# Performance work log

Measured on AMD Instinct MI355X. Metric: run time of the kernel, lower is better.

Reference implementation:

```python
import math
import jax, jax.numpy as jnp
from jax import lax
import numpy as np


D_MODEL = 1024
BATCH = 2
SEQ = 8192
DEPTH = 4

GRID_W = 64
CTX_LEN = 256
EPS = 1e-6

DN_H = 4
DN_DK = 128
DN_DV = 128
SHORT_CONV = 3
GLA_H = 4
GLA_DK = 64
GLA_DV = 128
GLA_RANK = 16
GLA_TAU = 16.0
CHUNK = 64
REC_SIZES = (DN_H * DN_DK, DN_H * DN_DK, DN_H * DN_DV, DN_H * DN_DV, 2 * DN_H, 2 * DN_H,
             GLA_H * GLA_DK, GLA_H * GLA_DK, GLA_H * GLA_DV, GLA_H * GLA_DV, 2 * GLA_RANK)
REC_IN = sum(REC_SIZES)
REC_MIX = DN_H * DN_DV + GLA_H * GLA_DV

ATT_H = 8
ATT_KVH = 2
ATT_G = ATT_H // ATT_KVH
ATT_HD = 128
ATT_QKV = (ATT_H + 2 * ATT_KVH) * ATT_HD
Q_BLOCK = 128
ROPE_THETA = 10000.0
ROPE_PAIRS = ATT_HD // 4

D_FF = 2816
FFN_CONV = 3


def _rms(x):
    xf = x.astype(jnp.float32)
    return (xf * lax.rsqrt(jnp.mean(xf * xf, axis=-1, keepdims=True) + EPS)).astype(x.dtype)


def _l2n(x):
    return x * lax.rsqrt(jnp.sum(x * x, axis=-1, keepdims=True) + EPS)


def _modulate(h, shift, scale):
    return h * (1.0 + scale) + shift


def _ada(cond, w, b):
    m = (jax.nn.silu(cond) @ w + b)[:, None, :]
    return jnp.split(m, 6, axis=-1)


def _dwconv(x, w):
    K = w.shape[0]
    p = K // 2
    T = x.shape[1]
    xp = jnp.pad(x, ((0, 0), (p, p), (0, 0)))
    out = xp[:, 0:T] * w[0]
    for i in range(1, K):
        out = out + xp[:, i:i + T] * w[i]
    return out


def _heads(a, n_heads):
    B, T, _ = a.shape
    return jnp.swapaxes(a.reshape(B, T, n_heads, -1), 1, 2)


def _tokens(a):
    B, H, T, hd = a.shape
    return jnp.swapaxes(a, 1, 2).reshape(B, T, H * hd)


def _identity(a):
    return a


def _reverse(a):
    return jnp.flip(a, axis=2)


def _delta_chunked(q, k, v, g, beta, s0):
    B, H, T, _ = q.shape
    dv = v.shape[-1]
    n = T // CHUNK
    q, k, v = (a.reshape(B, H, n, CHUNK, a.shape[-1]) for a in (q, k, v))
    g, beta = (a.reshape(B, H, n, CHUNK) for a in (g, beta))
    G = jnp.cumsum(g, axis=-1)
    incl = jnp.tril(jnp.ones((CHUNK, CHUNK), bool))
    decay = jnp.exp(jnp.where(incl, G[..., :, None] - G[..., None, :], -jnp.inf))
    kb = k * beta[..., None]
    A = jnp.tril(jnp.einsum('bhnid,bhnjd->bhnij', kb, k) * decay, -1)
    eye = jnp.eye(CHUNK, dtype=q.dtype)
    tinv = lax.linalg.triangular_solve(eye + A, jnp.broadcast_to(eye, A.shape),
                                       left_side=True, lower=True, unit_diagonal=True)
    u = tinv @ (v * beta[..., None])
    w = tinv @ (kb * jnp.exp(G)[..., None])
    intra = jnp.einsum('bhnid,bhnjd->bhnij', q, k) * decay
    q_dec = q * jnp.exp(G)[..., None]
    k_dec = k * jnp.exp(G[..., -1:] - G)[..., None]
    g_last = jnp.exp(G[..., -1])

    def step(S, xs):
        qd, kd, w_c, u_c, a_c, gl = xs
        v_new = u_c - w_c @ S
        o = qd @ S + a_c @ v_new
        return S * gl[..., None, None] + jnp.swapaxes(kd, -1, -2) @ v_new, o

    xs = tuple(jnp.moveaxis(a, 2, 0) for a in (q_dec, k_dec, w, u, intra, g_last))
    S, o = lax.scan(step, s0, xs)
    return jnp.moveaxis(o, 0, 2).reshape(B, H, T, dv), S


def _gla_chunked(q, k, v, log_a, s0):
    B, H, T, _ = q.shape
    dv = v.shape[-1]
    n = T // CHUNK
    q, k, v, log_a = (a.reshape(B, H, n, CHUNK, a.shape[-1]) for a in (q, k, v, log_a))
    b = jnp.cumsum(log_a, axis=3)
    b_mid = b[:, :, :, CHUNK // 2:CHUNK // 2 + 1]
    att = jnp.tril(jnp.einsum('bhnid,bhnjd->bhnij', q * jnp.exp(b - b_mid), k * jnp.exp(b_mid - b)))
    o_intra = att @ v
    q_inter = q * jnp.exp(b)
    k_state = k * jnp.exp(b[..., -1:, :] - b)
    a_last = jnp.exp(b[..., -1, :])

    def step(S, xs):
        qd, kd, vc, al = xs
        o = qd @ S
        return S * al[..., :, None] + jnp.swapaxes(kd, -1, -2) @ vc, o

    xs = tuple(jnp.moveaxis(a, 2, 0) for a in (q_inter, k_state, v, a_last))
    S, o_inter = lax.scan(step, s0, xs)
    o = o_intra + jnp.moveaxis(o_inter, 0, 2)
    return o.reshape(B, H, T, dv), S


def _bidir_scan(scan_fn, shared_c, dir_c, shared_l, dir_l, state_shape):
    out_c = 0.0
    out_l = 0.0
    for d in range(2):
        f = _identity if d == 0 else _reverse
        args_c = [f(a) for a in shared_c] + [f(a[d]) for a in dir_c]
        args_l = [f(a) for a in shared_l] + [f(a[d]) for a in dir_l]
        o_c, s_c = scan_fn(*args_c, jnp.zeros(state_shape, jnp.float32))
        o_l, _ = scan_fn(*args_l, s_c)
        out_c = out_c + f(o_c)
        out_l = out_l + f(o_l)
    return out_c, out_l


def _recurrent_mixer(h_c, h_l, w_in, conv_w, a_log, dt_bias, dn_norm, gla_w2, gla_b2, gla_norm, w_out):
    offs = np.cumsum(REC_SIZES)[:-1].tolist()
    f32 = jnp.float32

    def prep(h):
        B, T, _ = h.shape
        dq, dk, dv, dz, da, db, gq, gk, gv, gr, gg = jnp.split(h @ w_in, offs, axis=-1)
        qkv = jax.nn.silu(_dwconv(jnp.concatenate([dq, dk, dv], axis=-1), conv_w)).astype(f32)
        dq, dk, dv = jnp.split(qkv, [DN_H * DN_DK, 2 * DN_H * DN_DK], axis=-1)
        dq = _l2n(_heads(dq, DN_H)) * DN_DK ** -0.5
        dk = _l2n(_heads(dk, DN_H))
        dv = _heads(dv, DN_H)
        g = -jnp.exp(a_log) * jax.nn.softplus(da.astype(f32).reshape(B, T, 2, DN_H) + dt_bias)
        beta = jax.nn.sigmoid(db.astype(f32).reshape(B, T, 2, DN_H))
        g = jnp.transpose(g, (2, 0, 3, 1))
        beta = jnp.transpose(beta, (2, 0, 3, 1))
        gq = _heads(gq.astype(f32), GLA_H) * GLA_DK ** -0.5
        gk = _heads(gk.astype(f32), GLA_H)
        gv = _heads(gv.astype(f32), GLA_H)
        la = jnp.einsum('btdr,drk->dbtk', gg.astype(f32).reshape(B, T, 2, GLA_RANK), gla_w2) + gla_b2[:, None, None, :]
        la = jax.nn.log_sigmoid(la) / GLA_TAU
        la = jnp.transpose(la.reshape(2, B, T, GLA_H, GLA_DK), (0, 1, 3, 2, 4))
        return (dq, dk, dv), (g, beta), (gq, gk, gv), (la,), _heads(dz, DN_H), _heads(gr, GLA_H)

    dn_sc, dn_dc, gla_sc, gla_dc, z_c, r_c = prep(h_c)
    dn_sl, dn_dl, gla_sl, gla_dl, z_l, r_l = prep(h_l)
    B = h_l.shape[0]
    dn_c, dn_l = _bidir_scan(_delta_chunked, dn_sc, dn_dc, dn_sl, dn_dl, (B, DN_H, DN_DK, DN_DV))
    gla_c, gla_l = _bidir_scan(_gla_chunked, gla_sc, gla_dc, gla_sl, gla_dl, (B, GLA_H, GLA_DK, GLA_DV))

    def merge(dn, gla, z, r, dtype):
        dn = _rms(dn) * dn_norm * jax.nn.silu(z)
        gla = _rms(gla) * gla_norm * jax.nn.silu(r)
        return jnp.concatenate([_tokens(dn), _tokens(gla)], axis=-1).astype(dtype) @ w_out

    return merge(dn_c, gla_c, z_c, r_c, h_c.dtype), merge(dn_l, gla_l, z_l, r_l, h_l.dtype)


def _rope_half(x, ang):
    x1, x2 = jnp.split(x.astype(jnp.float32), 2, axis=-1)
    cos = jnp.cos(ang)[:, None, :]
    sin = jnp.sin(ang)[:, None, :]
    return jnp.concatenate([x1 * cos - x2 * sin, x1 * sin + x2 * cos], axis=-1)


def _rope2d(x, ang_row, ang_col):
    xr, xc = jnp.split(x, 2, axis=-1)
    return jnp.concatenate([_rope_half(xr, ang_row), _rope_half(xc, ang_col)], axis=-1).astype(x.dtype)


def _attend(q, k, v):
    s = jnp.einsum('bqkgd,bskd->bkgqs', q.astype(jnp.float32), k.astype(jnp.float32)) * ATT_HD ** -0.5
    p = jax.nn.softmax(s, axis=-1)
    return jnp.einsum('bkgqs,bskd->bqkgd', p.astype(v.dtype), v)


def _attention_mixer(h_c, h_l, w_qkv, q_norm, k_norm, w_out, ang_row, ang_col, need_ctx):
    def prep(h, rotary):
        B, T, _ = h.shape
        q, k, v = jnp.split(h @ w_qkv, [ATT_H * ATT_HD, (ATT_H + ATT_KVH) * ATT_HD], axis=-1)
        q = _rms(q.reshape(B, T, ATT_H, ATT_HD)) * q_norm
        k = _rms(k.reshape(B, T, ATT_KVH, ATT_HD)) * k_norm
        if rotary:
            q = _rope2d(q, ang_row, ang_col)
            k = _rope2d(k, ang_row, ang_col)
        return q.reshape(B, T, ATT_KVH, ATT_G, ATT_HD), k, v.reshape(B, T, ATT_KVH, ATT_HD)

    qc, kc, vc = prep(h_c, False)
    ql, kl, vl = prep(h_l, True)
    keys = jnp.concatenate([kc, kl], axis=1)
    vals = jnp.concatenate([vc, vl], axis=1)
    B, T, _ = h_l.shape
    nb = T // Q_BLOCK
    qb = jnp.moveaxis(ql.reshape(B, nb, Q_BLOCK, ATT_KVH, ATT_G, ATT_HD), 1, 0)
    ol = lax.map(lambda qblk: _attend(qblk, keys, vals), qb)
    ol = jnp.moveaxis(ol, 0, 1).reshape(B, T, ATT_H * ATT_HD) @ w_out
    if need_ctx:
        oc = _attend(qc, kc, vc).reshape(B, h_c.shape[1], ATT_H * ATT_HD) @ w_out
    else:
        oc = None
    return oc, ol


def _conv_ffn(h, w_up, conv_w, w_down):
    gate, val = jnp.split(h @ w_up, 2, axis=-1)
    gate = _dwconv(gate, conv_w)
    return (jax.nn.silu(gate) * val) @ w_down


def setup_inputs(seed: int = 0) -> dict:
    key = jax.random.key(seed)
    ks = iter(jax.random.split(key, 32))
    f32 = jnp.float32

    def nrm(shape, scale):
        return jax.random.normal(next(ks), shape, f32) * scale

    def gain(shape):
        return 1.0 + nrm(shape, 0.02)

    NE = (DEPTH + 1) // 2
    NO = DEPTH // 2
    dt = jnp.exp(jax.random.uniform(next(ks), (NE, 2, DN_H), f32, math.log(1e-3), math.log(1e-1)))
    return {
        'x': nrm((BATCH, SEQ, D_MODEL), 1.0),
        'c': nrm((BATCH, D_MODEL), 1.0),
        'ctx': nrm((BATCH, CTX_LEN, D_MODEL), 1.0),
        'c_ctx': nrm((D_MODEL,), 1.0),
        'mod_w': nrm((DEPTH, D_MODEL, 6 * D_MODEL), 0.5 * D_MODEL ** -0.5),
        'mod_b': nrm((DEPTH, 6 * D_MODEL), 0.02),
        'rec_w_in': nrm((NE, D_MODEL, REC_IN), D_MODEL ** -0.5),
        'rec_conv': nrm((NE, SHORT_CONV, 2 * DN_H * DN_DK + DN_H * DN_DV), 0.5),
        'dn_a_log': jnp.log(jax.random.uniform(next(ks), (NE, 2, DN_H), f32, 1.0, 16.0)),
        'dn_dt_bias': dt + jnp.log(-jnp.expm1(-dt)),
        'dn_norm': gain((NE, DN_DV)),
        'gla_w2': nrm((NE, 2, GLA_RANK, GLA_H * GLA_DK), GLA_RANK ** -0.5),
        'gla_b2': nrm((NE, 2, GLA_H * GLA_DK), 0.1),
        'gla_norm': gain((NE, GLA_DV)),
        'rec_w_out': nrm((NE, REC_MIX, D_MODEL), REC_MIX ** -0.5),
        'att_w_qkv': nrm((NO, D_MODEL, ATT_QKV), D_MODEL ** -0.5),
        'att_q_norm': gain((NO, ATT_HD)),
        'att_k_norm': gain((NO, ATT_HD)),
        'att_w_out': nrm((NO, ATT_H * ATT_HD, D_MODEL), (ATT_H * ATT_HD) ** -0.5),
        'ffn_w_up': nrm((DEPTH, D_MODEL, 2 * D_FF), D_MODEL ** -0.5),
        'ffn_conv': nrm((DEPTH, FFN_CONV, D_FF), 0.5),
        'ffn_w_down': nrm((DEPTH, D_FF, D_MODEL), D_FF ** -0.5),
        'final_norm': gain((D_MODEL,)),
    }


def reference(x, c, ctx, c_ctx, mod_w, mod_b, rec_w_in, rec_conv, dn_a_log, dn_dt_bias, dn_norm,
              gla_w2, gla_b2, gla_norm, rec_w_out, att_w_qkv, att_q_norm, att_k_norm, att_w_out,
              ffn_w_up, ffn_conv, ffn_w_down, final_norm):
# ... rest of the reference not shown
```

## Files before the change

### kernel.hip

```cpp
#include <hip/hip_runtime.h>
#include <hip/hip_cooperative_groups.h>
#include <cstdio>
#include <cstdint>
namespace cg = cooperative_groups;

#ifndef MK_COOP
#define MK_COOP 1
#endif

typedef unsigned short bf16_t;
typedef short bf16x8 __attribute__((ext_vector_type(8)));
typedef short s16x4 __attribute__((ext_vector_type(4)));
typedef float f32x16 __attribute__((ext_vector_type(16)));
typedef float f32x8 __attribute__((ext_vector_type(8)));
typedef float f32x4 __attribute__((ext_vector_type(4)));
typedef unsigned u32x4 __attribute__((ext_vector_type(4)));
#define DI __device__ __forceinline__
#define LBAR() do { asm volatile("s_waitcnt lgkmcnt(0)" ::: "memory"); __builtin_amdgcn_s_barrier(); asm volatile("" ::: "memory"); } while (0)
#define MFMA32(a, b, c) __builtin_amdgcn_mfma_f32_32x32x16_bf16((a), (b), (c), 0, 0, 0)

constexpr int DM = 1024, TB = 8448, CTXL = 256, LAT = 8192, MROWS = 2 * TB;
constexpr int NCH = 132;
constexpr int DFF = 2816;
constexpr int NREC = 3840;
// ... 120 lines not shown
            XB_SPIN(xb_ld(&bar[XB_XGEN(b.x)]) == gen, bar);
            __builtin_amdgcn_fence(__ATOMIC_ACQUIRE, "agent");
            asm volatile("s_waitcnt vmcnt(0)" ::: "memory");
        }
    }
    __syncthreads();
}

__device__ __forceinline__ void ph_init(const P& p, char* lds) {
  const int tid = TIDX();
  float* sc = (float*)lds;
  float* red = sc + 3072;
  for (int i = tid; i < 3072; i += 512) { const int r = i >> 10, k = i & 1023; const float v = r < 2 ? p.c[r * 1024 + k] : p.c_ctx[k]; sc[i] = siluf(v); }
  __syncthreads();
  float* mods = (float*)(p.ws + OFF_MODS);
  for (int job = BIDX(); job < 192; job += GDIM()) {
    const int col = job * 128 + (tid & 127), kq = tid >> 7;
    const int L = col / 6144, cl = col - L * 6144;
    const float* w = p.mod_w + ((size_t)L * 1024 + kq * 256) * 6144 + cl;
    float a0 = 0.f, a1 = 0.f, a2 = 0.f;
#pragma unroll 8
    for (int k = 0; k < 256; ++k) { const float wv = w[(size_t)k * 6144]; const int kk = kq * 256 + k; a0 += sc[kk] * wv; a1 += sc[1024 + kk] * wv; a2 += sc[2048 + kk] * wv; }
    red[(kq * 3 + 0) * 128 + (tid & 127)] = a0; red[(kq * 3 + 1) * 128 + (tid & 127)] = a1; red[(kq * 3 + 2) * 128 + (tid & 127)] = a2;
    __syncthreads();
    if (tid < 384) { const int r = tid >> 7, cc = tid & 127; const int c2 = job * 128 + cc; const int L2 = c2 / 6144, cl2 = c2 - L2 * 6144;
      const float s = red[(0 * 3 + r) * 128 + cc] + red[(1 * 3 + r) * 128 + cc] + red[(2 * 3 + r) * 128 + cc] + red[(3 * 3 + r) * 128 + cc] + p.mod_b[L2 * 6144 + cl2];
      mods[((size_t)L2 * 3 + r) * 6144 + cl2] = s; }
    __syncthreads();
  }
  f32x4* xr = (f32x4*)(p.ws + OFF_XRES);
  for (size_t i = (size_t)BIDX() * 512 + tid; i < (size_t)MROWS * 256; i += (size_t)GDIM() * 512) {
    const int R = (int)(i >> 8), c4 = (int)(i & 255); const int b = R >= TB ? 1 : 0, pp = R - b * TB;
    const float* src = pp < CTXL ? p.ctx + ((size_t)b * CTXL + pp) * 1024 : p.x + ((size_t)b * LAT + (pp - CTXL)) * 1024;
    xr[i] = *(const f32x4*)(src + c4 * 4);
  }
}

DI int rec_src_col(int n) { if (n < 2048) return n; if (n < 3584) return n + 16; if (n < 3600) return 2048 + (n - 3584); if (n < 3632) return n; return -1; }
__device__ __forceinline__ void cvt_weight(const float* __restrict__ W, bf16_t* __restrict__ Wt, int K, int Nsrc, int Npad, bool perm, int skipb) {
  const size_t items = (size_t)Npad * (K >> 3);
  const int bid = BIDX() - skipb, nb = GDIM() - skipb;
  if (bid < 0) return;
  for (size_t it = (size_t)bid * 512 + TIDX(); it < items; it += (size_t)nb * 512) {
    const int n = (int)(it % Npad), kb = (int)(it / Npad);
    const int s = perm ? rec_src_col(n) : n;
    float v[8];
#pragma unroll
    for (int j = 0; j < 8; ++j) v[j] = s >= 0 ? W[(size_t)(kb * 8 + j) * Nsrc + s] : 0.f;
    u32x4 w = {cvtpk(v[0], v[1]), cvtpk(v[2], v[3]), cvtpk(v[4], v[5]), cvtpk(v[6], v[7])};
    *(u32x4*)(Wt + (size_t)n * K + kb * 8) = w;
  }
}

__device__ __forceinline__ void ph_norm(const P& p, int L, int which) {
  const int tid = TIDX(), wid = tid >> 6, lane = tid & 63, l16 = lane & 15, sub = lane >> 4;
  const float* xr = (const float*)(p.ws + OFF_XRES);
  bf16_t* hb = (bf16_t*)(p.ws + OFF_HBF);
  const float* mods = (const float*)(p.ws + OFF_MODS) + (size_t)L * 3 * 6144;
  for (int R4 = (BIDX() * 8 + wid) * 4; R4 < MROWS; R4 += GDIM() * 32) {
    const int R = R4 + sub;
    const float* row = xr + (size_t)R * 1024 + l16 * 4;
    f32x4 v[16]; float ss = 0.f;
#pragma unroll
    for (int i = 0; i < 16; ++i) v[i] = *(const f32x4*)(row + i * 64);
#pragma unroll
    for (int i = 0; i < 16; ++i) ss += v[i][0] * v[i][0] + v[i][1] * v[i][1] + v[i][2] * v[i][2] + v[i][3] * v[i][3];
    ss += __shfl_xor(ss, 1); ss += __shfl_xor(ss, 2); ss += __shfl_xor(ss, 4); ss += __shfl_xor(ss, 8);
    const float rs = rsqrtf(ss * (1.f / 1024.f) + EPSF);
    const float* mr = mods + (size_t)modrow_of(R) * 6144 + which * 3072 + l16 * 4;
    bf16_t* dst = hb + (size_t)R * 1024 + l16 * 4;
#pragma unroll
    for (int i = 0; i < 16; ++i) { const f32x4 sh = *(const f32x4*)(mr + i * 64), scl = *(const f32x4*)(mr + 1024 + i * 64);
      float o[4];
#pragma unroll
      for (int j = 0; j < 4; ++j) o[j] = v[i][j] * rs * (1.f + scl[j]) + sh[j];
      uint2 w; w.x = cvtpk(o[0], o[1]); w.y = cvtpk(o[2], o[3]);
      *(uint2*)(dst + i * 64) = w; }
  }
}

struct EpiRec { bf16_t* P1; bf16_t* P2; float* SM;
  DI void operator()(int row, int col, float v) const {
    if (col < 1536) P1[(size_t)row * 1536 + col] = f2bf(v);
    else if (col < 3584) P2[(size_t)row * 2048 + (col - 1536)] = f2bf(v);
    else { const int lc = col - 3584; if (lc < 48) SM[(size_t)row * 64 + lc] = v; } } };
struct EpiBf { bf16_t* O; int ldc;
  DI void operator()(int row, int col, float v) const { O[(size_t)row * ldc + col] = f2bf(v); } };
struct EpiRes { float* X; const float* gate;
  DI void operator()(int row, int col, float v) const { float* q = X + (size_t)row * 1024 + col; *q = *q + gate[(size_t)modrow_of(row) * 6144 + col] * v; } };

template <class Epi>
__device__ __forceinline__ void gemm_phase(char* lds, const bf16_t* __restrict__ A, int lda, const bf16_t* __restrict__ Bt, int K, int nN, const Epi epi, bool skipctx = false) {
  const int tid = TIDX(), wid = tid >> 6, lane = tid & 63, r32 = lane & 31, hi = lane >> 5;
  const int wm = wid >> 1, wn = wid & 1;
  const int nk = K >> 6;
  constexpr int RS = 144, ASZ = 256 * RS, BSZ = 128 * RS, STG = ASZ + BSZ;
  const int ntiles = (skipctx ? 64 : MROWS / 256) * nN;
  const int srow = tid >> 3, spc = tid & 7;
  for (int t = BIDX(); t < ntiles; t += GDIM()) {
    int pm = t / nN; const int pn = t - pm * nN; if (skipctx) pm = pm + 1 + (pm >= 32 ? 1 : 0);
    const bf16_t* Ab = A + (size_t)(pm * 256 + srow) * lda + spc * 8;
    const bf16_t* Bb = Bt + (size_t)(pn * 128 + srow) * K + spc * 8;
    f32x16 acc00 = {}, acc01 = {}, acc10 = {}, acc11 = {};
    bf16x8 ra0, ra1, ra2, ra3, rb0, rb1;
#define GLOAD(kt) do { const int ko = (kt) * 64; ra0 = *(const bf16x8*)(Ab + ko); ra1 = *(const bf16x8*)(Ab + (size_t)64 * lda + ko); ra2 = *(const bf16x8*)(Ab + (size_t)128 * lda + ko); \
    ra3 = *(const bf16x8*)(Ab + (size_t)192 * lda + ko); rb0 = *(const bf16x8*)(Bb + ko); rb1 = *(const bf16x8*)(Bb + (size_t)64 * K + ko); } while (0)
#define SWRITE(buf) do { char* sb = lds + (buf) * STG + srow * RS + spc * 16; *(bf16x8*)(sb) = ra0; *(bf16x8*)(sb + 64 * RS) = ra1; *(bf16x8*)(sb + 128 * RS) = ra2; *(bf16x8*)(sb + 192 * RS) = ra3; \
    *(bf16x8*)(sb + ASZ) = rb0; *(bf16x8*)(sb + ASZ + 64 * RS) = rb1; } while (0)
    GLOAD(0); SWRITE(0); __syncthreads();
    for (int kt = 0; kt < nk; ++kt) {
      const int cur = kt & 1;
      if (kt + 1 < nk) GLOAD(kt + 1);
// ... 107 lines not shown
            PG8_WAIT_V(8); PG8_WAIT_L(0); PG8_BAR; PG8_MMA(1, 0, At, B0); PG8_MMA(1, 1, At, B1); PG8_BAR; PG8_SCHED;
            PG8_LDB(B0, 1, 0); PG8_LDB(B1, 1, 1); PG8_SCHED; PG8_LDA(At, 1, 0); PG8_STAGE(PG8_SA(0, 1), a2 + hstepA, voffA);
            PG8_WAIT_V(8); PG8_WAIT_L(0); PG8_BAR; PG8_MMA(0, 0, At, B0); PG8_MMA(0, 1, At, B1); PG8_BAR; PG8_SCHED;
            PG8_LDA(At, 1, 1); PG8_STAGE(PG8_SB(1, 0), b3, voffB); PG8_STAGE(PG8_SB(1, 1), b3 + hstep, voffB); PG8_STAGE(PG8_SA(1, 0), a3, voffA);
            PG8_WAIT_V(8); PG8_WAIT_L(0); PG8_BAR; PG8_MMA(1, 0, At, B0); PG8_MMA(1, 1, At, B1); PG8_BAR; PG8_SCHED;
            } else {
            PG8_LDB(B0, 0, 0); PG8_SCHED; PG8_LDA(At, 0, 0); PG8_STAGE(PG8_SA(1, 1), a1 + hstepA, voffA);
            PG8_WAIT_L(8); PG8_BAR; PG8_WAIT_L(0); PG8_MMA(0, 0, At, B0); PG8_BAR; PG8_SCHED;
            PG8_LDB(B1, 0, 1); PG8_STAGE(PG8_SB(0, 0), b2, voffB);
            PG8_BAR; PG8_WAIT_L(0); PG8_MMA(0, 1, At, B1); PG8_BAR;
            PG8_LDA(At, 0, 1); PG8_STAGE(PG8_SA(0, 0), a2, voffA);
            PG8_BAR; PG8_WAIT_L(0); PG8_MMA(1, 0, At, B0); PG8_BAR; PG8_SCHED;
            PG8_STAGE(PG8_SB(0, 1), b2 + hstep, voffB);
            PG8_WAIT_V(6); PG8_BAR; PG8_MMA(1, 1, At, B1); PG8_BAR;
            PG8_LDB(B0, 1, 0); PG8_SCHED; PG8_LDA(At, 1, 0); PG8_STAGE(PG8_SA(0, 1), a2 + hstepA, voffA);
            PG8_WAIT_L(8); PG8_BAR; PG8_WAIT_L(0); PG8_MMA(0, 0, At, B0); PG8_BAR; PG8_SCHED;
            PG8_LDB(B1, 1, 1); PG8_STAGE(PG8_SB(1, 0), b3, voffB);
            PG8_BAR; PG8_WAIT_L(0); PG8_MMA(0, 1, At, B1); PG8_BAR;
            PG8_LDA(At, 1, 1); PG8_STAGE(PG8_SA(1, 0), a3, voffA);
            PG8_BAR; PG8_WAIT_L(0); PG8_MMA(1, 0, At, B0); PG8_BAR; PG8_SCHED;
            PG8_STAGE(PG8_SB(1, 1), b3 + hstep, voffB);
            PG8_WAIT_V(6); PG8_BAR; PG8_MMA(1, 1, At, B1); PG8_BAR;
            }
        }
        if constexpr (ALIGN_EPI) { if (wr == 0) PG8_BAR; }
        if constexpr (!Epi::AFTER_DRAIN) { E(acc, cur, wr, wc, fr, fq); S.done(cur); }
        if (!has_next) break;
#pragma unroll
        for (int a = 0; a < 2; ++a)
#pragma unroll
            for (int b = 0; b < 2; ++b)
#pragma unroll
                for (int m = 0; m < 4; ++m)
#pragma unroll
                    for (int n = 0; n < 2; ++n) acc[a][b][m][n] = (f32x4){0.f, 0.f, 0.f, 0.f};
        cur = nxt; cA = nA; cB = nB; ++ui;
        if constexpr (ALIGN_EPI) { if (wr == 1) PG8_BAR; }
    }
    PG8_WAIT_V(0);
    if constexpr (!ALIGN_EPI) { if (wr == 0) PG8_BAR; }
    PG8_BAR;
    if constexpr (Epi::AFTER_DRAIN) { E.fused(acc, cur, wr, wc, fr, fq, lds, wid, lane); S.done(cur); }
#undef PG8_SA
#undef PG8_SB
#undef PG8_STAGE
#undef PG8_LDA
#undef PG8_LDB
#undef PG8_MMA
#undef PG8_WAIT_V
#undef PG8_WAIT_L
#undef PG8_BAR
#undef PG8_SCHED
}
struct SchedX { StaticOrder so; bool skip;
  __device__ __forceinline__ bool next(int i, Unit& u) const { if (!so.next(i, u)) return false; if (skip) u.pm = u.pm + 1 + (u.pm >= 32 ? 1 : 0); return true; }
  __device__ __forceinline__ void a_ready(const Unit&) const {}
  __device__ __forceinline__ void done(const Unit&) const {} };
}
struct EpiRec8 { static constexpr bool PERM = false, AFTER_DRAIN = false; bf16_t* P1; bf16_t* P2; float* SM;
  DI void operator()(const f32x4 (&acc)[2][2][4][2], const pg8::Unit& u, int wr, int wc, int fr, int fq) const {
#pragma unroll
    for (int ai = 0; ai < 2; ++ai)
#pragma unroll
      for (int m = 0; m < 4; ++m) { const size_t row = (size_t)u.pm * 256 + ai * 128 + wr * 64 + m * 16 + fr;
#pragma unroll
        for (int bj = 0; bj < 2; ++bj)
#pragma unroll
          for (int n = 0; n < 2; ++n) { const int col = u.pn * 256 + bj * 128 + wc * 32 + n * 16 + fq * 4; const f32x4 v = acc[ai][bj][m][n];
            if (u.pn < 6) { uint2 w; w.x = cvtpk(v[0], v[1]); w.y = cvtpk(v[2], v[3]); *(uint2*)(P1 + row * 1536 + col) = w; }
            else if (u.pn < 14) { uint2 w; w.x = cvtpk(v[0], v[1]); w.y = cvtpk(v[2], v[3]); *(uint2*)(P2 + row * 2048 + (col - 1536)) = w; }
            else { const int lc = col - 3584; if (lc < 48) *(f32x4*)(SM + row * 64 + lc) = v; } } } } };
struct EpiBf8 { static constexpr bool PERM = false, AFTER_DRAIN = false; bf16_t* O; int ldc;
  DI void operator()(const f32x4 (&acc)[2][2][4][2], const pg8::Unit& u, int wr, int wc, int fr, int fq) const {
#pragma unroll
    for (int ai = 0; ai < 2; ++ai)
#pragma unroll
      for (int m = 0; m < 4; ++m) { const size_t row = (size_t)u.pm * 256 + ai * 128 + wr * 64 + m * 16 + fr;
#pragma unroll
        for (int bj = 0; bj < 2; ++bj)
#pragma unroll
          for (int n = 0; n < 2; ++n) { const int col = u.pn * 256 + bj * 128 + wc * 32 + n * 16 + fq * 4; const f32x4 v = acc[ai][bj][m][n];
            uint2 w; w.x = cvtpk(v[0], v[1]); w.y = cvtpk(v[2], v[3]); *(uint2*)(O + row * ldc + col) = w; } } } };
struct EpiRes8 { static constexpr bool PERM = false, AFTER_DRAIN = false; float* X; const float* gate;
  DI void operator()(const f32x4 (&acc)[2][2][4][2], const pg8::Unit& u, int wr, int wc, int fr, int fq) const {
    const float* gr = gate + (size_t)modrow_of(u.pm * 256) * 6144;
#pragma unroll
    for (int bj = 0; bj < 2; ++bj)
#pragma unroll
      for (int n = 0; n < 2; ++n) { const int col = u.pn * 256 + bj * 128 + wc * 32 + n * 16 + fq * 4; const f32x4 gv = *(const f32x4*)(gr + col);
#pragma unroll
        for (int ai = 0; ai < 2; ++ai)
#pragma unroll
          for (int m = 0; m < 4; ++m) { const size_t row = (size_t)u.pm * 256 + ai * 128 + wr * 64 + m * 16 + fr;
            f32x4* q = (f32x4*)(X + row * 1024 + col); *q = *q + gv * acc[ai][bj][m][n]; } } } };
template <class Epi>
__device__ __forceinline__ void gemm8(char* lds, const bf16_t* A, int lda, const bf16_t* Bt, int K, int N, bool skipctx, const Epi& E) {
  pg8::Gemm g{A, Bt, skipctx ? 16384 : MROWS, N, K, lda};
  pg8::SchedX S; S.so.init(g.M, N, GDIM(), BIDX()); S.skip = skipctx;
  pg8::gemm_phase<Epi, pg8::SchedX, true, true>((PG8_LAS unsigned char*)lds, g, S, E);
}

__device__ __forceinline__ void ph_dnprep(const P& p, char* lds, int e) {
  const int tid = TIDX(), wid = tid >> 6, lane = tid & 63;
  const bf16_t* P1 = (const bf16_t*)(p.ws + OFF_D + D_P1);
  bf16_t* QQ = (bf16_t*)(p.ws + OFF_D + D_QQ); bf16_t* QK = (bf16_t*)(p.ws + OFF_D + D_QK); bf16_t* QV = (bf16_t*)(p.ws + OFF_D + D_QV);
  bf16_t* KT = (bf16_t*)(p.ws + OFF_D + D_KT);
  const float* SM = (const float*)(p.ws + OFF_SM); float* GB = (float*)(p.ws + OFF_GB);
  const float* cw = p.rec_conv + (size_t)e * 3 * 1536;
  bf16_t* kl = (bf16_t*)lds;
  for (int job = BIDX(); job < MROWS / 64; job += GDIM()) {
    const int R0 = job * 64;
    for (int tt = 0; tt < 8; ++tt) {
      const int tl = wid * 8 + tt, R = R0 + tl; const int b = R >= TB ? 1 : 0, pp = R - b * TB;
      const bool hasp = !(pp == 0 || pp == CTXL), hasn = !(pp == CTXL - 1 || pp == TB - 1);
#pragma unroll
      for (int part = 0; part < 3; ++part) {
        const int ch = part * 512 + lane * 8;
        const bf16x8 zc = *(const bf16x8*)(P1 + (size_t)R * 1536 + ch);
        bf16x8 zp = {}, zn = {};
        if (hasp) zp = *(const bf16x8*)(P1 + (size_t)(R - 1) * 1536 + ch);
        if (hasn) zn = *(const bf16x8*)(P1 + (size_t)(R + 1) * 1536 + ch);
        float o[8]; float ss = 0.f;
#pragma unroll
        for (int j = 0; j < 8; ++j) { const float a = bf2f((bf16_t)zp[j]) * cw[ch + j] + bf2f((bf16_t)zc[j]) * cw[1536 + ch + j] + bf2f((bf16_t)zn[j]) * cw[3072 + ch + j];
          o[j] = siluf(a); ss += o[j] * o[j]; }
        if (part < 2) {
          ss += __shfl_xor(ss, 1); ss += __shfl_xor(ss, 2); ss += __shfl_xor(ss, 4); ss += __shfl_xor(ss, 8);
          float sc = rsqrtf(ss + EPSF); if (part == 0) sc *= 0.08838834764831845f;
#pragma unroll
          for (int j = 0; j < 8; ++j) o[j] *= sc;
        }
        u32x4 w = {cvtpk(o[0], o[1]), cvtpk(o[2], o[3]), cvtpk(o[4], o[5]), cvtpk(o[6], o[7])};
        bf16_t* dst = part == 0 ? QQ : (part == 1 ? QK : QV);
        *(u32x4*)(dst + (size_t)R * 512 + lane * 8) = w;
        if (part == 1) *(u32x4*)(kl + tl * 512 + lane * 8) = w;
      }
      if (lane < 16) {
        const int q = lane & 7;
        if (lane < 8) { const float da = SM[(size_t)R * 64 + q]; GB[(size_t)R * 16 + q] = -expf(p.dn_a_log[e * 8 + q]) * softplusf(da + p.dn_dt_bias[e * 8 + q]); }
        else { const float db = SM[(size_t)R * 64 + 8 + q]; GB[(size_t)R * 16 + 8 + q] = sigmf(db); }
      }
    }
    __syncthreads();
    {
      const int b = R0 >= TB ? 1 : 0, c = (R0 - b * TB) / 64; const int h = tid >> 7, dk = tid & 127;
      bf16_t* dst = KT + ((((size_t)b * 4 + h) * NCH + c) * 128 + dk) * 64;
#pragma unroll
      for (int g8 = 0; g8 < 8; ++g8) { unsigned w[4];
#pragma unroll
        for (int j = 0; j < 4; ++j) { const unsigned lo = kl[(g8 * 8 + 2 * j) * 512 + tid], hi2 = kl[(g8 * 8 + 2 * j + 1) * 512 + tid]; w[j] = lo | (hi2 << 16); }
        *(u32x4*)(dst + g8 * 8) = (u32x4){w[0], w[1], w[2], w[3]}; }
// ... 474 lines not shown
    __syncthreads(); SWAIT(); SWRITE(1, SO);
    RESC(alA); __syncthreads();
  }
  SBAR(); qkt(pB0, pB1, (bf16_t*)((char*)K_lds + SHM_K), qr, r32, hi);
  finishSM(pA0, pA1, alA, l_reg, pa0, pa1, pa2, pa3); SBAR();
  pv_d0(o, vb0, pa0, pa1, pa2, pa3); partialSM(pB0, pB1, m_reg, mnB, alB);
  __syncthreads(); RESC(alB);
  finishSM(pB0, pB1, alB, l_reg, pa0, pa1, pa2, pa3); SBAR();
  pv_d0(o, vb0 + (int)SHM_V, pa0, pa1, pa2, pa3);
  if (hi == 0) li_l[r32] = l_reg; asm volatile("s_waitcnt lgkmcnt(0)" ::: "memory");
  float rli[16];
#pragma unroll
  for (int r = 0; r < 16; ++r) rli[r] = __builtin_amdgcn_rcpf(li_l[crow(r, hi)]);
  bf16_t* Ow = Ob + (long)(wid * QBLK) * LDO;
#pragma unroll
  for (int r = 0; r < 16; ++r) { int orow = crow(r, hi);
    for (int d0 = 0; d0 < 4; ++d0) Ow[(long)orow * LDO + d0 * 32 + r32] = f2bf(o[d0][r] * rli[r]); }
#undef SLOAD
#undef SWRITE
#undef SWAIT
#undef RESC
}
}

__device__ __forceinline__ void ph_attn(const P& p, char* lds, bool need_ctx) {
  const bf16_t* QKV = (const bf16_t*)(p.ws + OFF_D); bf16_t* hb = (bf16_t*)(p.ws + OFF_HBF);
  const int nunits = need_ctx ? 528 : 512;
  for (int u = BIDX(); u < nunits; u += GDIM()) {
    int b, h, seq; size_t qrow;
    if (u < 512) { b = u >> 8; const int rem = u & 255; h = rem >> 5; qrow = (size_t)b * TB + CTXL + (size_t)(rem & 31) * 256; seq = TB; }
    else { const int uu = u - 512; b = uu >> 3; h = uu & 7; qrow = (size_t)b * TB; seq = CTXL; }
    const int kvh = h >> 2;
    const bf16_t* Kh = QKV + (size_t)b * TB * 1536 + 1024 + kvh * 128;
    const bf16_t* Vh = QKV + (size_t)b * TB * 1536 + 1280 + kvh * 128;
    at::attn_dense_body(QKV + qrow * 1536 + h * 128, Kh, Vh, hb + qrow * 1024 + h * 128, seq, lds);
    __syncthreads();
  }
}

__device__ __forceinline__ void ph_final(const P& p) {
  const int tid = TIDX(), wid = tid >> 6, lane = tid & 63;
  const float* xr = (const float*)(p.ws + OFF_XRES);
  for (int q = BIDX() * 8 + wid; q < 2 * LAT; q += GDIM() * 8) {
    const int b = q >> 13, t = q & (LAT - 1); const float* row = xr + ((size_t)b * TB + CTXL + t) * 1024;
    f32x4 v[4]; float ss = 0.f;
#pragma unroll
    for (int i = 0; i < 4; ++i) { v[i] = *(const f32x4*)(row + i * 256 + lane * 4); ss += v[i][0] * v[i][0] + v[i][1] * v[i][1] + v[i][2] * v[i][2] + v[i][3] * v[i][3]; }
    ss = wave_sum(ss); const float rs = rsqrtf(ss * (1.f / 1024.f) + EPSF);
#pragma unroll
    for (int i = 0; i < 4; ++i) { const int c0 = i * 256 + lane * 4; const f32x4 g = *(const f32x4*)(p.final_norm + c0); f32x4 o = v[i] * rs * g; *(f32x4*)(p.out + (size_t)q * 1024 + c0) = o; }
  }
}

constexpr int NPHASES = 42;
#ifndef ONLY_PH
#define ONLY_PH -1
#endif
#define EN(x) (ONLY_PH < 0 || ONLY_PH == (x))
#ifndef PROBE_REP
#define PROBE_REP -1
#endif
#define RUN(cls, ...) do { if (EN(cls)) { for (int rep_ = 0; rep_ < ((PROBE_REP == (cls)) ? 2 : 1); ++rep_) { if (rep_) xcd_barrier(*xbp); __VA_ARGS__; } } } while (0)
__device__ __forceinline__ void run_phase(const P& p0, int ph, char* lds, const XcdBarrier* xbp) {
  P p = p0; { size_t zoff = 0; asm volatile("" : "+s"(zoff)); p.ws = p0.ws + zoff; }
  if (ph == NPHASES - 1) { if (EN(11)) ph_final(p); return; }
  const int q = ph - 1; int L, sub;
  if (q < 11) { L = 0; sub = q; } else if (q < 20) { L = 1; sub = q - 11; } else if (q < 31) { L = 2; sub = q - 20; } else { L = 3; sub = q - 31; }
  const bool even = (L & 1) == 0; const int e = L >> 1;
  bf16_t* W1 = (bf16_t*)(p.ws + OFF_WC); bf16_t* W2 = (bf16_t*)(p.ws + OFF_WC + WC_W2);
  bf16_t* hb = (bf16_t*)(p.ws + OFF_HBF); float* xr = (float*)(p.ws + OFF_XRES);
  const float* mods = (const float*)(p.ws + OFF_MODS) + (size_t)L * 3 * 6144;
  bf16_t* W3 = (bf16_t*)(p.ws + OFF_W3);
#define CVT_MIX(LL, skipb) do { const int L_ = (LL); if ((L_ & 1) == 0) { cvt_weight(p.rec_w_in + (size_t)(L_ >> 1) * 1024 * 3632, W1, 1024, 3632, NREC, true, skipb); cvt_weight(p.rec_w_out + (size_t)(L_ >> 1) * 1024 * 1024, W3, 1024, 1024, 1024, false, skipb); } \
    else { cvt_weight(p.att_w_qkv + (size_t)(L_ >> 1) * 1024 * 1536, W1, 1024, 1536, 1536, false, skipb); cvt_weight(p.att_w_out + (size_t)(L_ >> 1) * 1024 * 1024, W3, 1024, 1024, 1024, false, skipb); } } while (0)
#define CVT_FFN(LL, skipb) do { const int L_ = (LL); cvt_weight(p.ffn_w_up + (size_t)L_ * 1024 * 5632, W1, 1024, 5632, 5632, false, skipb); cvt_weight(p.ffn_w_down + (size_t)L_ * DFF * 1024, W2, DFF, 1024, 1024, false, skipb); } while (0)
  if (ph == 0) { RUN(0, ph_init(p, lds); CVT_MIX(0, 0)); return; }
  int fs = even ? sub - 7 : sub - 5;
  if (fs >= 0) {
    if (fs == 0) { RUN(1, ph_norm(p, L, 1)); }
    else if (fs == 1) { RUN(2, gemm8(lds, hb, 1024, W1, 1024, 5632, L == 3, EpiBf8{(bf16_t*)(p.ws + OFF_D), 5632})); }
    else if (fs == 2) { if (EN(8)) ph_ffnact(p, L); }
    else { if (EN(2)) { gemm8(lds, (const bf16_t*)(p.ws + OFF_D) + DFF, 5632, W2, DFF, 1024, L == 3, EpiRes8{xr, mods + 5 * 1024}); if (L < 3) CVT_MIX(L + 1, 8); } }
    return;
  }
  if (even) {
    switch (sub) {
      case 0: RUN(1, ph_norm(p, L, 0)); break;
      case 1: RUN(2, gemm8(lds, hb, 1024, W1, 1024, NREC, false, EpiRec8{(bf16_t*)(p.ws + OFF_D + D_P1), (bf16_t*)(p.ws + OFF_D + D_P2), (float*)(p.ws + OFF_SM)})); break;
      case 2: RUN(3, ph_dnprep(p, lds, e)); break;
      case 3: RUN(4, ph_dn_d1(p, lds); ph_gla_b(p, lds, e)); break;
      case 4: RUN(5, if (BIDX() < 64) { dn_scan(p, lds, BIDX()); } else if (BIDX() < 128) { gla_scan(p, lds, BIDX() - 64, e); });
        if (PROBE_REP == 55) { xcd_barrier(*xbp); if (BIDX() < 64) { dn_scan(p, lds, BIDX()); } }
        if (PROBE_REP == 56) { xcd_barrier(*xbp); if (BIDX() >= 64 && BIDX() < 128) { gla_scan(p, lds, BIDX() - 64, e); } }
        break;
      case 5: RUN(7, ph_merge(p, e)); break;
      case 6: if (EN(2)) { gemm8(lds, hb, 1024, W3, 1024, 1024, false, EpiRes8{xr, mods + 2 * 1024}); CVT_FFN(L, 8); } break;
    }
  } else {
    const int o = L >> 1;
    switch (sub) {
      case 0: RUN(1, ph_norm(p, L, 0)); break;
      case 1: RUN(2, gemm8(lds, hb, 1024, W1, 1024, 1536, false, EpiBf8{(bf16_t*)(p.ws + OFF_D), 1536})); break;
      case 2: if (EN(9)) ph_qknorm(p, lds, o); break;
      case 3: RUN(10, ph_attn(p, lds, L != 3)); break;
      case 4: if (EN(2)) { gemm8(lds, hb, 1024, W3, 1024, 1024, L == 3, EpiRes8{xr, mods + 2 * 1024}); CVT_FFN(L, L == 3 ? 0 : 8); } break;
    }
  }
}

template <bool COOP>
__global__ void __launch_bounds__(512, 1) mk_kernel(P p, int ph0, int ph1) {
  extern __shared__ __attribute__((aligned(16))) char smem[];
  if constexpr (COOP) {
    if (ph0 < 0) cg::this_grid().sync();
    volatile LAS unsigned* st = (volatile LAS unsigned*)(smem + LDS_BYTES);
    if (threadIdx.x < 4) st[threadIdx.x] = 0u;
    __syncthreads();
    XcdBarrier xb = xcd_barrier_post((unsigned*)(p.ws + OFF_BAR), st);
    for (int ph = ph0; ph < ph1; ++ph) {
      run_phase(p, ph, smem, &xb);
      if (ph + 1 < ph1) xcd_barrier(xb);
      if (PROBE_REP == 99 && ph == 0) { for (int q = 0; q < 20; ++q) xcd_barrier(xb); }
    }
  } else {
    for (int ph = ph0; ph < ph1; ++ph) run_phase(p, ph, smem, nullptr);
  }
}

extern "C" void kernel_launch(void* const* d_in, const int* in_sizes, int n_in, void* d_out, int out_size, void* d_ws, size_t ws_size, hipStream_t stream) {
  if (n_in != 23 || ws_size < WS_NEED) { fprintf(stderr, "kernel_launch: bad n_in %d or ws %zu < %zu\n", n_in, ws_size, (size_t)WS_NEED); return; }
  P p{};
  const float** f = (const float**)&p;
  for (int i = 0; i < 23; ++i) f[i] = (const float*)d_in[i];
  p.out = (float*)d_out; p.ws = (char*)d_ws;
  static int inited = 0, grid_blocks = 0;
  if (!inited) {
    hipFuncSetAttribute((const void*)mk_kernel<true>, hipFuncAttributeMaxDynamicSharedMemorySize, LDS_BYTES + 16);
    hipFuncSetAttribute((const void*)mk_kernel<false>, hipFuncAttributeMaxDynamicSharedMemorySize, LDS_BYTES);
    int dev = 0, cus = 0, per_cu = 0;
    hipGetDevice(&dev); hipDeviceGetAttribute(&cus, hipDeviceAttributeMultiprocessorCount, dev);
    hipOccupancyMaxActiveBlocksPerMultiprocessor(&per_cu, mk_kernel<true>, 512, LDS_BYTES + 16);
    if (per_cu > 1) per_cu = 1;
    grid_blocks = cus * per_cu; if (grid_blocks > 256) grid_blocks = 256; if (grid_blocks < 128) grid_blocks = 128;
    inited = 1;
  }
#if MK_COOP
  int ph0 = 0, ph1 = NPHASES;
  void* args[] = {&p, &ph0, &ph1};
  hipMemsetAsync((char*)d_ws + OFF_BAR, 0, 3456 * 4, stream);
  hipError_t er = hipLaunchCooperativeKernel((const void*)mk_kernel<true>, dim3(grid_blocks), dim3(512), args, LDS_BYTES + 16, stream);
  if (er != hipSuccess) fprintf(stderr, "cooperative launch failed: %s (grid %d)\n", hipGetErrorString(er), grid_blocks);
#else
  for (int ph = 0; ph < NPHASES; ++ph) hipLaunchKernelGGL(mk_kernel<false>, dim3(256), dim3(512), LDS_BYTES, stream, p, ph, ph + 1);
#endif
}
```

Before: 5.637 ms.

## Split residual GEMMs into latent/context parts and overlap ctx GEMM with latent norm

The out-projection and FFN-down residual GEMMs are split into a latent-rows pass and a small context-rows pass run by 8 blocks. The remaining blocks concurrently run the following RMSNorm over latent rows, and a separate small phase normalizes the context rows. The aim is to hide the norm phase behind the GEMM tail, at the cost of more phases and barriers (NPHASES goes from 42 to 48). It also risks load imbalance on the 8 blocks handling the context tiles.

```diff
diff --git a/kernel.hip b/kernel.hip
--- a/kernel.hip
+++ b/kernel.hip
@@ -196,12 +196,17 @@
   }
 }
 
-__device__ __forceinline__ void ph_norm(const P& p, int L, int which) {
+__device__ __forceinline__ void ph_norm(const P& p, int L, int which, int mode, int skipb) {
   const int tid = TIDX(), wid = tid >> 6, lane = tid & 63, l16 = lane & 15, sub = lane >> 4;
   const float* xr = (const float*)(p.ws + OFF_XRES);
   bf16_t* hb = (bf16_t*)(p.ws + OFF_HBF);
   const float* mods = (const float*)(p.ws + OFF_MODS) + (size_t)L * 3 * 6144;
-  for (int R4 = (BIDX() * 8 + wid) * 4; R4 < MROWS; R4 += GDIM() * 32) {
+  const int bid = BIDX() - skipb, nb = GDIM() - skipb;
+  if (bid < 0) return;
+  const int nquads = mode == 0 ? MROWS / 4 : (mode == 1 ? 2 * LAT / 4 : 2 * CTXL / 4);
+  for (int q = bid * 8 + wid; q < nquads; q += nb * 8) {
+    int R4;
+    if (mode == 0) R4 = q * 4; else if (mode == 1) R4 = q < LAT / 4 ? CTXL + q * 4 : TB + CTXL + (q - LAT / 4) * 4; else R4 = q < CTXL / 4 ? q * 4 : TB + (q - CTXL / 4) * 4;
     const int R = R4 + sub;
     const float* row = xr + (size_t)R * 1024 + l16 * 4;
     f32x4 v[16]; float ss = 0.f;
@@ -415,8 +420,10 @@
 #undef PG8_BAR
 #undef PG8_SCHED
 }
-struct SchedX { StaticOrder so; bool skip;
-  __device__ __forceinline__ bool next(int i, Unit& u) const { if (!so.next(i, u)) return false; if (skip) u.pm = u.pm + 1 + (u.pm >= 32 ? 1 : 0); return true; }
+struct SchedX { StaticOrder so; int mode;
+  __device__ __forceinline__ bool next(int i, Unit& u) const {
+    if (mode == 2) { if (i != 0 || so.c >= 8) return false; u.pm = (so.c >> 2) ? 33 : 0; u.pn = so.c & 3; return true; }
+    if (!so.next(i, u)) return false; if (mode == 1) u.pm = u.pm + 1 + (u.pm >= 32 ? 1 : 0); return true; }
   __device__ __forceinline__ void a_ready(const Unit&) const {}
   __device__ __forceinline__ void done(const Unit&) const {} };
 }
@@ -457,9 +464,9 @@
           for (int m = 0; m < 4; ++m) { const size_t row = (size_t)u.pm * 256 + ai * 128 + wr * 64 + m * 16 + fr;
             f32x4* q = (f32x4*)(X + row * 1024 + col); *q = *q + gv * acc[ai][bj][m][n]; } } } };
 template <class Epi>
-__device__ __forceinline__ void gemm8(char* lds, const bf16_t* A, int lda, const bf16_t* Bt, int K, int N, bool skipctx, const Epi& E) {
-  pg8::Gemm g{A, Bt, skipctx ? 16384 : MROWS, N, K, lda};
-  pg8::SchedX S; S.so.init(g.M, N, GDIM(), BIDX()); S.skip = skipctx;
+__device__ __forceinline__ void gemm8(char* lds, const bf16_t* A, int lda, const bf16_t* Bt, int K, int N, int mode, const Epi& E) {
+  pg8::Gemm g{A, Bt, mode == 1 ? 16384 : MROWS, N, K, lda};
+  pg8::SchedX S; S.so.init(g.M, N, GDIM(), BIDX()); S.mode = mode;
   pg8::gemm_phase<Epi, pg8::SchedX, true, true>((PG8_LAS unsigned char*)lds, g, S, E);
 }
 
@@ -1040,7 +1047,6 @@
   }
 }
 
-constexpr int NPHASES = 42;
 #ifndef ONLY_PH
 #define ONLY_PH -1
 #endif
@@ -1049,51 +1055,64 @@
 #define PROBE_REP -1
 #endif
 #define RUN(cls, ...) do { if (EN(cls)) { for (int rep_ = 0; rep_ < ((PROBE_REP == (cls)) ? 2 : 1); ++rep_) { if (rep_) xcd_barrier(*xbp); __VA_ARGS__; } } } while (0)
+enum { OP_INIT, OP_N1FULL, OP_IN, OP_PREP, OP_D1, OP_SCAN, OP_MERGE, OP_OUTLAT, OP_OUTCTX_N2LAT, OP_N2CTX, OP_UP, OP_ACT, OP_DOWNLAT, OP_DOWNCTX_N1LAT, OP_N1CTX,
+       OP_QKV, OP_QKNORM, OP_ATTN, OP_N2FULL, OP_FINAL };
+constexpr int NPHASES = 48;
+__device__ __forceinline__ void decode_phase(int ph, int& op, int& L) {
+  if (ph == 0) { op = OP_INIT; L = 0; return; }
+  if (ph == NPHASES - 1) { op = OP_FINAL; L = 3; return; }
+  int q = ph - 1;
+  if (q < 14) { L = 0; if (q == 0) { op = OP_N1FULL; return; } q -= 1; }
+  else if (q < 25) { L = 1; q -= 14; }
+  else if (q < 38) { L = 2; q -= 25; }
+  else { L = 3; q -= 38; }
+  if ((L & 1) == 0) {
+    if (q < 5) { op = OP_IN + q; return; }
+    q -= 5;
+  } else {
+    if (q < 3) { op = OP_QKV + q; return; }
+    q -= 3;
+  }
+  if (L < 3) { const int t[8] = {OP_OUTLAT, OP_OUTCTX_N2LAT, OP_N2CTX, OP_UP, OP_ACT, OP_DOWNLAT, OP_DOWNCTX_N1LAT, OP_N1CTX}; op = t[q]; }
+  else { const int t[5] = {OP_OUTLAT, OP_N2FULL, OP_UP, OP_ACT, OP_DOWNLAT}; op = t[q]; }
+}
 __device__ __forceinline__ void run_phase(const P& p0, int ph, char* lds, const XcdBarrier* xbp) {
   P p = p0; { size_t zoff = 0; asm volatile("" : "+s"(zoff)); p.ws = p0.ws + zoff; }
-  if (ph == NPHASES - 1) { if (EN(11)) ph_final(p); return; }
-  const int q = ph - 1; int L, sub;
-  if (q < 11) { L = 0; sub = q; } else if (q < 20) { L = 1; sub = q - 11; } else if (q < 31) { L = 2; sub = q - 20; } else { L = 3; sub = q - 31; }
-  const bool even = (L & 1) == 0; const int e = L >> 1;
-  bf16_t* W1 = (bf16_t*)(p.ws + OFF_WC); bf16_t* W2 = (bf16_t*)(p.ws + OFF_WC + WC_W2);
+  int op, L; decode_phase(ph, op, L);
+  const int e = L >> 1, o = L >> 1;
+  bf16_t* W1 = (bf16_t*)(p.ws + OFF_WC); bf16_t* W2 = (bf16_t*)(p.ws + OFF_WC + WC_W2); bf16_t* W3 = (bf16_t*)(p.ws + OFF_W3);
   bf16_t* hb = (bf16_t*)(p.ws + OFF_HBF); float* xr = (float*)(p.ws + OFF_XRES);
   const float* mods = (const float*)(p.ws + OFF_MODS) + (size_t)L * 3 * 6144;
-  bf16_t* W3 = (bf16_t*)(p.ws + OFF_W3);
 #define CVT_MIX(LL, skipb) do { const int L_ = (LL); if ((L_ & 1) == 0) { cvt_weight(p.rec_w_in + (size_t)(L_ >> 1) * 1024 * 3632, W1, 1024, 3632, NREC, true, skipb); cvt_weight(p.rec_w_out + (size_t)(L_ >> 1) * 1024 * 1024, W3, 1024, 1024, 1024, false, skipb); } \
     else { cvt_weight(p.att_w_qkv + (size_t)(L_ >> 1) * 1024 * 1536, W1, 1024, 1536, 1536, false, skipb); cvt_weight(p.att_w_out + (size_t)(L_ >> 1) * 1024 * 1024, W3, 1024, 1024, 1024, false, skipb); } } while (0)
 #define CVT_FFN(LL, skipb) do { const int L_ = (LL); cvt_weight(p.ffn_w_up + (size_t)L_ * 1024 * 5632, W1, 1024, 5632, 5632, false, skipb); cvt_weight(p.ffn_w_down + (size_t)L_ * DFF * 1024, W2, DFF, 1024, 1024, false, skipb); } while (0)
-  if (ph == 0) { RUN(0, ph_init(p, lds); CVT_MIX(0, 0)); return; }
-  int fs = even ? sub - 7 : sub - 5;
-  if (fs >= 0) {
-    if (fs == 0) { RUN(1, ph_norm(p, L, 1)); }
-    else if (fs == 1) { RUN(2, gemm8(lds, hb, 1024, W1, 1024, 5632, L == 3, EpiBf8{(bf16_t*)(p.ws + OFF_D), 5632})); }
-    else if (fs == 2) { if (EN(8)) ph_ffnact(p, L); }
-    else { if (EN(2)) { gemm8(lds, (const bf16_t*)(p.ws + OFF_D) + DFF, 5632, W2, DFF, 1024, L == 3, EpiRes8{xr, mods + 5 * 1024}); if (L < 3) CVT_MIX(L + 1, 8); } }
-    return;
-  }
-  if (even) {
-    switch (sub) {
-      case 0: RUN(1, ph_norm(p, L, 0)); break;
-      case 1: RUN(2, gemm8(lds, hb, 1024, W1, 1024, NREC, false, EpiRec8{(bf16_t*)(p.ws + OFF_D + D_P1), (bf16_t*)(p.ws + OFF_D + D_P2), (float*)(p.ws + OFF_SM)})); break;
-      case 2: RUN(3, ph_dnprep(p, lds, e)); break;
-      case 3: RUN(4, ph_dn_d1(p, lds); ph_gla_b(p, lds, e)); break;
-      case 4: RUN(5, if (BIDX() < 64) { dn_scan(p, lds, BIDX()); } else if (BIDX() < 128) { gla_scan(p, lds, BIDX() - 64, e); });
+  switch (op) {
+    case OP_INIT: RUN(0, ph_init(p, lds); CVT_MIX(0, 0)); break;
+    case OP_N1FULL: RUN(1, ph_norm(p, L, 0, 0, 0)); break;
+    case OP_IN: RUN(2, gemm8(lds, hb, 1024, W1, 1024, NREC, 0, EpiRec8{(bf16_t*)(p.ws + OFF_D + D_P1), (bf16_t*)(p.ws + OFF_D + D_P2), (float*)(p.ws + OFF_SM)})); break;
+    case OP_PREP: RUN(3, ph_dnprep(p, lds, e)); break;
+    case OP_D1: RUN(4, ph_dn_d1(p, lds); ph_gla_b(p, lds, e)); break;
+    case OP_SCAN: RUN(5, if (BIDX() < 64) { dn_scan(p, lds, BIDX()); } else if (BIDX() < 128) { gla_scan(p, lds, BIDX() - 64, e); });
         if (PROBE_REP == 55) { xcd_barrier(*xbp); if (BIDX() < 64) { dn_scan(p, lds, BIDX()); } }
         if (PROBE_REP == 56) { xcd_barrier(*xbp); if (BIDX() >= 64 && BIDX() < 128) { gla_scan(p, lds, BIDX() - 64, e); } }
         break;
-      case 5: RUN(7, ph_merge(p, e)); break;
-      case 6: if (EN(2)) { gemm8(lds, hb, 1024, W3, 1024, 1024, false, EpiRes8{xr, mods + 2 * 1024}); CVT_FFN(L, 8); } break;
-    }
-  } else {
-    const int o = L >> 1;
-    switch (sub) {
-      case 0: RUN(1, ph_norm(p, L, 0)); break;
-      case 1: RUN(2, gemm8(lds, hb, 1024, W1, 1024, 1536, false, EpiBf8{(bf16_t*)(p.ws + OFF_D), 1536})); break;
-      case 2: if (EN(9)) ph_qknorm(p, lds, o); break;
-      case 3: RUN(10, ph_attn(p, lds, L != 3)); break;
-      case 4: if (EN(2)) { gemm8(lds, hb, 1024, W3, 1024, 1024, L == 3, EpiRes8{xr, mods + 2 * 1024}); CVT_FFN(L, L == 3 ? 0 : 8); } break;
-    }
-  }
+    case OP_MERGE: RUN(7, ph_merge(p, e)); break;
+    case OP_QKV: RUN(2, gemm8(lds, hb, 1024, W1, 1024, 1536, 0, EpiBf8{(bf16_t*)(p.ws + OFF_D), 1536})); break;
+    case OP_QKNORM: if (EN(9)) ph_qknorm(p, lds, o); break;
+    case OP_ATTN: RUN(10, ph_attn(p, lds, L != 3)); break;
+    case OP_OUTLAT: if (EN(2)) { gemm8(lds, hb, 1024, W3, 1024, 1024, 1, EpiRes8{xr, mods + 2 * 1024}); if (L == 3) CVT_FFN(L, 0); } break;
+    case OP_OUTCTX_N2LAT: if (EN(2)) { if (BIDX() < 8) gemm8(lds, hb, 1024, W3, 1024, 1024, 2, EpiRes8{xr, mods + 2 * 1024}); else ph_norm(p, L, 1, 1, 8); CVT_FFN(L, 8); } break;
+    case OP_N2CTX: if (EN(1)) ph_norm(p, L, 1, 2, 0); break;
+    case OP_N2FULL: if (EN(1)) ph_norm(p, L, 1, 0, 0); break;
+    case OP_UP: RUN(2, gemm8(lds, hb, 1024, W1, 1024, 5632, L == 3 ? 1 : 0, EpiBf8{(bf16_t*)(p.ws + OFF_D), 5632})); break;
+    case OP_ACT: if (EN(8)) ph_ffnact(p, L); break;
+    case OP_DOWNLAT: if (EN(2)) gemm8(lds, (const bf16_t*)(p.ws + OFF_D) + DFF, 5632, W2, DFF, 1024, 1, EpiRes8{xr, mods + 5 * 1024}); break;
+    case OP_DOWNCTX_N1LAT: if (EN(2)) { if (BIDX() < 8) gemm8(lds, (const bf16_t*)(p.ws + OFF_D) + DFF, 5632, W2, DFF, 1024, 2, EpiRes8{xr, mods + 5 * 1024}); else ph_norm(p, L + 1, 0, 1, 8); CVT_MIX(L + 1, 8); } break;
+    case OP_N1CTX: if (EN(1)) ph_norm(p, L + 1, 0, 2, 0); break;
+    case OP_FINAL: if (EN(11)) ph_final(p); break;
+  }
+#undef CVT_MIX
+#undef CVT_FFN
 }
 
 template <bool COOP>
```

New measurement: 5.564 ms. No clear change (-1.3%).
